# Performance work log

Measured on AMD Instinct MI355X. Metric: run time of the kernel, lower is better.

## Reference

```python
"""One inference step of a hybrid convolutional decoder trunk (parallel head groups).

Each layer: x -> RMSNorm -> ONE combined input projection (D_MODEL -> 5*GROUP_W columns) whose
columns are partitioned between two parallel head groups:
  group A (short gated conv, LFM2/Hymba style): yA = B * dwconv3(C * v)
  group B (Conformer conv module): u = GLU(p) -> causal depthwise conv (width 31, bias)
          -> LayerNorm over channels (per token) -> swish
concat(yA, yB) -> ONE output projection -> residual add; then RMSNorm -> SwiGLU FFN -> residual add.
Final RMSNorm.

Inputs:
  x_prompt     (BATCH, SEQ, D_MODEL)           new sequences, positions 0..SEQ-1
  x_sample     (DEC_BATCH, DEC_SEQ, D_MODEL)   new tokens at positions PAST_LEN..PAST_LEN+DEC_SEQ-1
  state_conv_a (DEPTH, DEC_BATCH, K_A-1, GROUP_W)  last K_A-1 inputs of the short-conv group's conv
  state_conv_b (DEPTH, DEC_BATCH, K_B-1, GROUP_W)  last K_B-1 inputs of the Conformer depthwise conv
  weights (stacked over DEPTH).
Outputs (tuple):
  y_prompt            (BATCH, SEQ, D_MODEL)
  y_sample            (DEC_BATCH, DEC_SEQ, D_MODEL)
  new_conv_a_prompt   (DEPTH, BATCH, K_A-1, GROUP_W)
  new_conv_b_prompt   (DEPTH, BATCH, K_B-1, GROUP_W)
  new_conv_a_sample   (DEPTH, DEC_BATCH, K_A-1, GROUP_W)
  new_conv_b_sample   (DEPTH, DEC_BATCH, K_B-1, GROUP_W)
"""
import jax, jax.numpy as jnp
from jax import lax

D_MODEL = 1024
BATCH = 8
SEQ = 2048
DEPTH = 1
DEC_BATCH = 128
DEC_SEQ = 8

MIX_W = D_MODEL
GROUP_W = MIX_W // 2
K_A = 3
K_B = 31
IN_COLS = 5 * GROUP_W
D_FF = ((8 * D_MODEL // 3 + 255) // 256) * 256
EPS = 1e-6


def rmsnorm(x, g):
    xf = x.astype(jnp.float32)
    r = xf * lax.rsqrt(jnp.mean(xf * xf, axis=-1, keepdims=True) + EPS)
    return (r * g.astype(jnp.float32)).astype(x.dtype)


def layernorm(x, g, b):
    xf = x.astype(jnp.float32)
    mu = jnp.mean(xf, axis=-1, keepdims=True)
    xc = xf - mu
    var = jnp.mean(xc * xc, axis=-1, keepdims=True)
    r = xc * lax.rsqrt(var + EPS) * g.astype(jnp.float32) + b.astype(jnp.float32)
    return r.astype(x.dtype)


def causal_dwconv(u, hist, w):
    """u (B,T,C), hist (B,K-1,C) previous inputs, w (K,C). Returns y (B,T,C), new hist (B,K-1,C)."""
    k, c = w.shape
    up = jnp.concatenate([hist.astype(u.dtype), u], axis=1)
    y = lax.conv_general_dilated(up, w.astype(u.dtype)[:, None, :], window_strides=(1,),
                                 padding='VALID', dimension_numbers=('NWC', 'WIO', 'NWC'),
                                 feature_group_count=c)
    return y, up[:, up.shape[1] - (k - 1):]


def layer(x, hist_a, hist_b, g_mix, w_in, conv_a_w, conv_b_w, conv_b_bias, ln_b_g, ln_b_b,
          w_out, g_ffn, w_gate, w_up, w_down):
    h = rmsnorm(x, g_mix)
    z = jnp.einsum('btd,dc->btc', h, w_in)
    b_gate, c_gate, v, glu_val, glu_gate = jnp.split(z, 5, axis=-1)
    conv_a, new_a = causal_dwconv(c_gate * v, hist_a, conv_a_w)
    y_a = b_gate * conv_a
    u_b = glu_val * jax.nn.sigmoid(glu_gate)
    conv_b, new_b = causal_dwconv(u_b, hist_b, conv_b_w)
    y_b = jax.nn.silu(layernorm(conv_b + conv_b_bias.astype(conv_b.dtype), ln_b_g, ln_b_b))
    x = x + jnp.einsum('btc,cd->btd', jnp.concatenate([y_a, y_b], axis=-1), w_out)
    h2 = rmsnorm(x, g_ffn)
    f = jax.nn.silu(jnp.einsum('btd,df->btf', h2, w_gate)) * jnp.einsum('btd,df->btf', h2, w_up)
    x = x + jnp.einsum('btf,fd->btd', f, w_down)
    return x, new_a, new_b


def setup_inputs(seed: int = 0) -> dict:
    key = jax.random.key(seed)
    ks = jax.random.split(key, 20)
    f32 = jnp.float32
    nrm = lambda k, s, sc: (jax.random.normal(k, s, f32) * sc).astype(f32)
    return {
        "x_prompt": nrm(ks[0], (BATCH, SEQ, D_MODEL), 1.0),
        "x_sample": nrm(ks[1], (DEC_BATCH, DEC_SEQ, D_MODEL), 1.0),
        "state_conv_a": nrm(ks[2], (DEPTH, DEC_BATCH, K_A - 1, GROUP_W), 1.0),
        "state_conv_b": nrm(ks[3], (DEPTH, DEC_BATCH, K_B - 1, GROUP_W), 1.0),
        "g_mix": 1.0 + nrm(ks[4], (DEPTH, D_MODEL), 0.1),
        "w_in": nrm(ks[5], (DEPTH, D_MODEL, IN_COLS), D_MODEL ** -0.5),
        "conv_a_w": nrm(ks[6], (DEPTH, K_A, GROUP_W), K_A ** -0.5),
        "conv_b_w": nrm(ks[7], (DEPTH, K_B, GROUP_W), K_B ** -0.5),
        "conv_b_bias": nrm(ks[8], (DEPTH, GROUP_W), 0.02),
        "ln_b_g": 1.0 + nrm(ks[9], (DEPTH, GROUP_W), 0.1),
        "ln_b_b": nrm(ks[10], (DEPTH, GROUP_W), 0.02),
        "w_out": nrm(ks[11], (DEPTH, MIX_W, D_MODEL), MIX_W ** -0.5),
        "g_ffn": 1.0 + nrm(ks[12], (DEPTH, D_MODEL), 0.1),
        "w_gate": nrm(ks[13], (DEPTH, D_MODEL, D_FF), D_MODEL ** -0.5),
        "w_up": nrm(ks[14], (DEPTH, D_MODEL, D_FF), D_MODEL ** -0.5),
        "w_down": nrm(ks[15], (DEPTH, D_FF, D_MODEL), D_FF ** -0.5),
        "g_final": 1.0 + nrm(ks[16], (D_MODEL,), 0.1),
    }


def reference(x_prompt, x_sample, state_conv_a, state_conv_b, g_mix, w_in, conv_a_w, conv_b_w,
              conv_b_bias, ln_b_g, ln_b_b, w_out, g_ffn, w_gate, w_up, w_down, g_final):
    xp, xs = x_prompt, x_sample
    bp = x_prompt.shape[0]
    pa, pb, sa, sb = [], [], [], []
    for l in range(DEPTH):
        params = (g_mix[l], w_in[l], conv_a_w[l], conv_b_w[l], conv_b_bias[l], ln_b_g[l], ln_b_b[l],
                  w_out[l], g_ffn[l], w_gate[l], w_up[l], w_down[l])
        za = jnp.zeros((bp, K_A - 1, GROUP_W), xp.dtype)
        zb = jnp.zeros((bp, K_B - 1, GROUP_W), xp.dtype)
        xp, npa, npb = layer(xp, za, zb, *params)
        xs, nsa, nsb = layer(xs, state_conv_a[l], state_conv_b[l], *params)
        pa.append(npa); pb.append(npb); sa.append(nsa); sb.append(nsb)
    y_prompt = rmsnorm(xp, g_final)
    y_sample = rmsnorm(xs, g_final)
    new_conv_a_prompt = jnp.stack(pa, axis=0)
    new_conv_b_prompt = jnp.stack(pb, axis=0)
    new_conv_a_sample = jnp.stack(sa, axis=0)
    new_conv_b_sample = jnp.stack(sb, axis=0)
    return (y_prompt, y_sample, new_conv_a_prompt, new_conv_b_prompt, new_conv_a_sample, new_conv_b_sample)
```

## Files before the change

kernel.hip:

```cpp
#include <hip/hip_runtime.h>
#include <cstdio>

#define LAS __attribute__((address_space(3)))
typedef unsigned short bf16_t;
typedef short bf16x8 __attribute__((ext_vector_type(8)));
typedef float f32x4 __attribute__((ext_vector_type(4)));
typedef float f32x2 __attribute__((ext_vector_type(2)));
typedef unsigned u32x4 __attribute__((ext_vector_type(4)));
typedef unsigned u32x2 __attribute__((ext_vector_type(2)));

constexpr int D = 1024, NP = 16384, NS = 1024, M = NP + NS;
constexpr int GW = 512, INC = 2560, FF = 2816, GU = 2 * FF;
constexpr int SEQ = 2048, NB = 8, DSEQ = 8, DB = 128, KA = 3, KB = 31;
constexpr float EPS = 1e-6f;
constexpr size_t O_Y = 0, O_NAP = (size_t)M * D, O_NBP = O_NAP + (size_t)NB * 2 * GW, O_NAS = O_NBP + (size_t)NB * 30 * GW, O_NBS = O_NAS + (size_t)DB * 2 * GW;
constexpr size_t WS_CTL = 0, CTL_BYTES = 16384;
constexpr size_t WS_WIN = WS_CTL + CTL_BYTES;
constexpr size_t WS_WOUT = WS_WIN + (size_t)INC * D * 2;
constexpr size_t WS_WGU = WS_WOUT + (size_t)D * D * 2;
constexpr size_t WS_WDN = WS_WGU + (size_t)GU * D * 2;
constexpr size_t WS_SS1 = WS_WDN + (size_t)D * FF * 2;
constexpr size_t WS_SS2 = WS_SS1 + (size_t)M * 16 * 4;
constexpr size_t WS_X1B = WS_SS2 + (size_t)M * 16 * 4;
constexpr size_t WS_R1 = WS_X1B + (size_t)M * D * 2;
constexpr size_t WS_H = WS_R1;
constexpr size_t WS_CV = WS_H + (size_t)M * D * 2;
constexpr size_t WS_BG = WS_CV + (size_t)M * GW * 2;
constexpr size_t WS_UB = WS_BG + (size_t)M * GW * 2;
constexpr size_t WS_YM = WS_UB + (size_t)M * GW * 2;
constexpr size_t WS_F = WS_R1;
constexpr size_t WS_END = WS_YM + (size_t)M * D * 2;
static_assert((size_t)M * FF * 2 <= WS_END - WS_R1, "F overlay");
static_assert(WS_END <= (size_t)256 * 1024 * 1024, "workspace");

constexpr int NTHREADS = 512, NWAVES = 8;
constexpr int LDS_BYTES = 144 * 1024, MISC_OFF = LDS_BYTES - 16;
constexpr int U_ROWS = 62, CB_OFF = U_ROWS * GW * 4;
static_assert(CB_OFF + 8 * GW * 4 <= MISC_OFF, "lds");

__device__ __forceinline__ unsigned cvt_pk_bf16(float lo, float hi) { unsigned r; asm volatile("v_cvt_pk_bf16_f32 %0, %1, %2" : "=v"(r) : "v"(lo), "v"(hi)); return r; }
__device__ __forceinline__ float bf_lo(unsigned w) { return __uint_as_float(w << 16); }
__device__ __forceinline__ float bf_hi(unsigned w) { return __uint_as_float(w & 0xffff0000u); }
__device__ __forceinline__ float sigmoidf_(float x) { return __builtin_amdgcn_rcpf(1.0f + __expf(-x)); }
__device__ __forceinline__ float wave_sum(float v) {
#pragma unroll
    for (int o = 1; o < 64; o <<= 1) v += __shfl_xor(v, o);
    return v;
}

#define XB_TMO      128
#define XB_XCNT(j)  (256  + 64 * (j))
#define XB_XSUB(j)  (1280 + 64 * (j))
#define XB_XGEN(j)  (2304 + 64 * (j))
#define XB_TOP      3328
#define XB_TOPGEN   3392
#define XCD_BAR_WORDS 3456
#define XB_SPIN_CAP (1u << 18)
static_assert(XCD_BAR_WORDS * 4 <= CTL_BYTES, "ctl");
__device__ __forceinline__ unsigned xb_ld(unsigned* p)              { return __hip_atomic_load(p, __ATOMIC_RELAXED, __HIP_MEMORY_SCOPE_AGENT); }
__device__ __forceinline__ unsigned xb_add(unsigned* p, unsigned v) { return __hip_atomic_fetch_add(p, v, __ATOMIC_RELAXED, __HIP_MEMORY_SCOPE_AGENT); }
__device__ __forceinline__ unsigned xb_xcc_id() { return (unsigned)__builtin_amdgcn_s_getreg((3 << 11) | 20) & 0xFu; }
#define XB_SPIN(cond, bar) do { unsigned _sp = 0; while (cond) { __builtin_amdgcn_s_sleep(1); \
    if ((++_sp & 255u) == 0u) { if (xb_ld(&(bar)[XB_TMO])) break; if (_sp > XB_SPIN_CAP) { atomicAdd(&(bar)[XB_TMO], 1u); break; } } } } while (0)
struct XcdBarrier { unsigned* bar; unsigned x; volatile LAS unsigned* st; };
__device__ __forceinline__ XcdBarrier xcd_barrier_post(unsigned* bar, volatile LAS unsigned* st) {
    XcdBarrier b; b.bar = bar; b.x = xb_xcc_id(); b.st = st;
    if (threadIdx.x == 0) (void)xb_add(&bar[XB_XCNT(b.x)], 1u);
    return b;
}
__device__ __forceinline__ void xcd_barrier_complete(unsigned* bar, unsigned x, unsigned& nloc, unsigned& nx) {
    const unsigned G = gridDim.x * gridDim.y * gridDim.z;
    unsigned sum, cnt, mine, sp = 0u;
    for (;;) {
        sum = 0u; cnt = 0u; mine = 0u;
#pragma unroll
        for (unsigned j = 0; j < 16; ++j) { const unsigned c = xb_ld(&bar[XB_XCNT(j)]); sum += c; cnt += (c > 0u) ? 1u : 0u; mine = (j == x) ? c : mine; }
        if (sum == G) break;
        __builtin_amdgcn_s_sleep(1);
        if ((++sp & 255u) == 0u) { if (xb_ld(&bar[XB_TMO])) break; if (sp > XB_SPIN_CAP) { atomicAdd(&bar[XB_TMO], 1u); break; } }
    }
    nloc = mine > 0u ? mine : 1u; nx = cnt > 0u ? cnt : 1u;
}
__device__ __forceinline__ void xcd_barrier(const XcdBarrier& b) {
    asm volatile("s_waitcnt vmcnt(0)" ::: "memory");
    __syncthreads();
    if (threadIdx.x == 0) {
        unsigned* bar = b.bar;
        __builtin_amdgcn_s_waitcnt(0);
        unsigned nloc = b.st[0], nx = b.st[1];
        if (nloc == 0u) { xcd_barrier_complete(bar, b.x, nloc, nx); b.st[0] = nloc; b.st[1] = nx; }
        const unsigned old = xb_add(&bar[XB_XSUB(b.x)], 1u);
        const unsigned gen = old / nloc;
        if (old + 1u == (gen + 1u) * nloc) {
            __builtin_amdgcn_fence(__ATOMIC_RELEASE, "agent");
            asm volatile("s_waitcnt vmcnt(0)" ::: "memory");
            const unsigned og = xb_add(&bar[XB_TOP], 1u);
            const unsigned tg = og / nx;
            if (og + 1u == (tg + 1u) * nx) xb_add(&bar[XB_TOPGEN], 1u);
            else XB_SPIN(xb_ld(&bar[XB_TOPGEN]) == tg, bar);
            __builtin_amdgcn_fence(__ATOMIC_ACQUIRE, "agent");
            xb_add(&bar[XB_XGEN(b.x)], 1u);
            asm volatile("s_waitcnt vmcnt(0)" ::: "memory");
        } else {
            XB_SPIN(xb_ld(&bar[XB_XGEN(b.x)]) == gen, bar);
            __builtin_amdgcn_fence(__ATOMIC_ACQUIRE, "agent");
            asm volatile("s_waitcnt vmcnt(0)" ::: "memory");
        }
    }
    __syncthreads();
}

namespace pg8 {
constexpr int BM = 256, BK = 64, HALF = 128, HTB = HALF * BK * 2, STAGE_BYTES = 8 * HTB, NXCD = 8, WGM = 8;
__host__ __device__ __forceinline__ int lds_byte(int r, int c) { const int st = (r >> 4) * 2 + (c >> 5), rr = r & 15, cc = c & 31, ob = rr * 64 + cc * 2; return st * 1024 + (ob ^ (((ob >> 9) & 1) << 5)); }
__host__ __device__ __forceinline__ void stage_rc(int b, int& R, int& C) { const int st = b / 1024, sb = b % 1024, swz = sb ^ (((sb >> 9) & 1) << 5); R = (st >> 1) * 16 + swz / 64; C = (st & 1) * 32 + (swz % 64) / 2; }
__host__ __device__ __forceinline__ int perm32(int rho) { const int n = rho >> 4, i = rho & 15; return 8 * (i >> 2) + 4 * n + (i & 3); }
struct Unit { int pm, pn; };
struct Gemm { const bf16_t* A; const bf16_t* Bt; int M, N, K; };
struct StaticOrder {
    int nM, nN, nwg, G, c;
    __host__ __device__ void init(int M_, int N_, int G_, int c_) { nM = M_ / BM; nN = N_ / BM; nwg = nM * nN; G = G_; c = c_; }
    __host__ __device__ bool next(int i, Unit& u) const {
        const long L = (long)i * G + c; if (L >= nwg) return false;
        int wgid = (int)L; { const int q = nwg / NXCD, r = nwg % NXCD, xcd = wgid % NXCD, off = wgid / NXCD; wgid = (xcd < r ? xcd * (q + 1) : r * (q + 1) + (xcd - r) * q) + off; }
        const int nig = WGM * nN, gid = wgid / nig, fm = gid * WGM, gsz = (nM - fm) < WGM ? (nM - fm) : WGM;
        u.pm = fm + ((wgid % nig) % gsz); u.pn = (wgid % nig) / gsz; return true;
    }
};
template <class Epi>
__device__ __forceinline__ void gemm_phase(LAS unsigned char* lds, const Gemm g, const StaticOrder& S, const Epi& E) {
    const int tid = threadIdx.x, wid = __builtin_amdgcn_readfirstlane(tid >> 6), lane = tid & 63, wr = wid >> 2, wc = wid & 3, fr = lane & 15, fq = lane >> 4;
    const int K = g.K, nt = K / BK;
    unsigned voffA[2], voffB[2];
#pragma unroll
    for (int i = 0; i < 2; ++i) { int R, C; stage_rc(tid * 16 + i * 8192, R, C); const int Rb = Epi::PERM ? ((R & ~31) + perm32(R & 31)) : R;
        voffA[i] = (unsigned)(R * K + C) * 2u; voffB[i] = (unsigned)(Rb * K + C) * 2u; }
    const size_t kstep = (size_t)(BK * 2);
    const size_t hstep = (size_t)HALF * K * 2;
    const size_t tstep = 2 * hstep;
    const unsigned ldsw = (unsigned)wid * 1024u;
    const int aoff = lds_byte(wr * 64 + fr, fq * 8), boff = lds_byte(wc * 32 + fr, fq * 8);
#define PG8_SA(b, h) (((b) * 2 + (h)) * HTB)
#define PG8_SB(b, h) ((4 + (b) * 2 + (h)) * HTB)
#define PG8_STAGE(bufoff, gbase, voff) do { _Pragma("unroll") for (int _i = 0; _i < 2; ++_i) \
        __builtin_amdgcn_global_load_lds((const unsigned*)((const char*)(gbase) + (voff)[_i]), (LAS unsigned*)(lds + (bufoff) + ldsw + _i * 8192), 16, 0, 0); } while (0)
#define PG8_LDA(dst, b, h) do { _Pragma("unroll") for (int m = 0; m < 4; ++m) _Pragma("unroll") for (int k = 0; k < 2; ++k) dst[m][k] = *(const LAS bf16x8*)(lds + PG8_SA(b, h) + aoff + m * 2048 + k * 1024); } while (0)
#define PG8_LDB(dst, b, h) do { _Pragma("unroll") for (int n = 0; n < 2; ++n) _Pragma("unroll") for (int k = 0; k < 2; ++k) dst[n][k] = *(const LAS bf16x8*)(lds + PG8_SB(b, h) + boff + n * 2048 + k * 1024); } while (0)
#define PG8_MMA(ai, bj, At, Bt) do { __builtin_amdgcn_s_setprio(1); _Pragma("unroll") for (int m = 0; m < 4; ++m) _Pragma("unroll") for (int n = 0; n < 2; ++n) _Pragma("unroll") for (int k = 0; k < 2; ++k) \
        acc[ai][bj][m][n] = __builtin_amdgcn_mfma_f32_16x16x32_bf16(Bt[n][k], At[m][k], acc[ai][bj][m][n], 0, 0, 0); __builtin_amdgcn_s_setprio(0); } while (0)
#define PG8_WAIT_V(n) asm volatile("s_waitcnt vmcnt(" #n ")" ::: "memory")
#define PG8_WAIT_L(n) asm volatile("s_waitcnt lgkmcnt(" #n ")" ::: "memory")
#define PG8_BAR __builtin_amdgcn_s_barrier()
#define PG8_SCHED __builtin_amdgcn_sched_barrier(0)
    Unit cur, nxt; int ui = 0;
    if (!S.next(0, cur)) return;
    f32x4 acc[2][2][4][2];
#pragma unroll
    for (int a = 0; a < 2; ++a)
#pragma unroll
        for (int b = 0; b < 2; ++b)
#pragma unroll
            for (int m = 0; m < 4; ++m)
#pragma unroll
                for (int n = 0; n < 2; ++n) acc[a][b][m][n] = (f32x4){0.f, 0.f, 0.f, 0.f};
    bf16x8 At[4][2], B0[2][2], B1[2][2];
    const char* cA = (const char*)g.A + (size_t)cur.pm * tstep; const char* cB = (const char*)g.Bt + (size_t)cur.pn * tstep;
    PG8_STAGE(PG8_SB(0, 0), cB, voffB); PG8_STAGE(PG8_SA(0, 0), cA, voffA); PG8_STAGE(PG8_SB(0, 1), cB + hstep, voffB); PG8_STAGE(PG8_SA(0, 1), cA + hstep, voffA);
    if (wr == 1) PG8_BAR;
    PG8_WAIT_V(4); PG8_BAR;
    PG8_STAGE(PG8_SB(1, 0), cB + kstep, voffB); PG8_STAGE(PG8_SA(1, 0), cA + kstep, voffA); PG8_STAGE(PG8_SB(1, 1), cB + hstep + kstep, voffB);
    PG8_WAIT_V(6); PG8_BAR;
    for (;;) {
        const bool has_next = S.next(ui + 1, nxt);
        const char* nA = has_next ? (const char*)g.A + (size_t)nxt.pm * tstep : cA; const char* nB = has_next ? (const char*)g.Bt + (size_t)nxt.pn * tstep : cB;
        for (int t = 0; t < nt; t += 2) {
            const bool last = (t == nt - 2);
            const char* a1 = cA + (size_t)(t + 1) * kstep;
            const char* a2 = last ? nA : cA + (size_t)(t + 2) * kstep; const char* b2 = last ? nB : cB + (size_t)(t + 2) * kstep;
            const char* a3 = a2 + kstep; const char* b3 = b2 + kstep;
            PG8_LDB(B0, 0, 0); PG8_SCHED; PG8_LDA(At, 0, 0); PG8_STAGE(PG8_SA(1, 1), a1 + hstep, voffA);
            PG8_WAIT_L(8); PG8_BAR; PG8_WAIT_L(0); PG8_MMA(0, 0, At, B0); PG8_BAR; PG8_SCHED;
            PG8_LDB(B1, 0, 1); PG8_STAGE(PG8_SB(0, 0), b2, voffB);
            PG8_BAR; PG8_WAIT_L(0); PG8_MMA(0, 1, At, B1); PG8_BAR;
            PG8_LDA(At, 0, 1); PG8_STAGE(PG8_SA(0, 0), a2, voffA);
            PG8_BAR; PG8_WAIT_L(0); PG8_MMA(1, 0, At, B0); PG8_BAR; PG8_SCHED;
            PG8_STAGE(PG8_SB(0, 1), b2 + hstep, voffB);
            PG8_WAIT_V(6); PG8_BAR; PG8_MMA(1, 1, At, B1); PG8_BAR;
            PG8_LDB(B0, 1, 0); PG8_SCHED; PG8_LDA(At, 1, 0); PG8_STAGE(PG8_SA(0, 1), a2 + hstep, voffA);
            PG8_WAIT_L(8); PG8_BAR; PG8_WAIT_L(0); PG8_MMA(0, 0, At, B0); PG8_BAR; PG8_SCHED;
            PG8_LDB(B1, 1, 1); PG8_STAGE(PG8_SB(1, 0), b3, voffB);
            PG8_BAR; PG8_WAIT_L(0); PG8_MMA(0, 1, At, B1); PG8_BAR;
            PG8_LDA(At, 1, 1); PG8_STAGE(PG8_SA(1, 0), a3, voffA);
            PG8_BAR; PG8_WAIT_L(0); PG8_MMA(1, 0, At, B0); PG8_BAR; PG8_SCHED;
            PG8_STAGE(PG8_SB(1, 1), b3 + hstep, voffB);
            PG8_WAIT_V(6); PG8_BAR; PG8_MMA(1, 1, At, B1); PG8_BAR;
        }
        E(acc, cur, wr, wc, fr, fq);
        if (!has_next) break;
#pragma unroll
        for (int a = 0; a < 2; ++a)
#pragma unroll
            for (int b = 0; b < 2; ++b)
#pragma unroll
                for (int m = 0; m < 4; ++m)
#pragma unroll
                    for (int n = 0; n < 2; ++n) acc[a][b][m][n] = (f32x4){0.f, 0.f, 0.f, 0.f};
        cur = nxt; cA = nA; cB = nB; ++ui;
    }
    PG8_WAIT_V(0);
    if (wr == 0) PG8_BAR;
    PG8_BAR;
#undef PG8_SA
#undef PG8_SB
#undef PG8_STAGE
#undef PG8_LDA
#undef PG8_LDB
#undef PG8_MMA
#undef PG8_WAIT_V
#undef PG8_WAIT_L
#undef PG8_BAR
#undef PG8_SCHED
}
}
using pg8::Unit; using pg8::HALF;

struct EpiIn {
    static constexpr bool PERM = true;
    bf16_t *CV, *BG, *UB;
    __device__ __forceinline__ void operator()(const f32x4 (&acc)[2][2][4][2], const Unit& u, int wr, int wc, int fr, int fq) const {
        const int row0 = u.pm * 256 + wr * 64 + fr;
        if (u.pn == 4 || u.pn == 5) {
            const int col0 = (u.pn - 4) * 256 + wc * 32 + 8 * fq;
#pragma unroll
            for (int ai = 0; ai < 2; ++ai)
#pragma unroll
                for (int m = 0; m < 4; ++m) { bf16_t* rowp = BG + (size_t)(row0 + ai * HALF + m * 16) * GW + col0;
#pragma unroll
                    for (int bj = 0; bj < 2; ++bj) { const f32x4 v0 = acc[ai][bj][m][0], v1 = acc[ai][bj][m][1];
                        u32x4 w; w.x = cvt_pk_bf16(v0[0], v0[1]); w.y = cvt_pk_bf16(v0[2], v0[3]); w.z = cvt_pk_bf16(v1[0], v1[1]); w.w = cvt_pk_bf16(v1[2], v1[3]);
                        *(u32x4*)(rowp + bj * HALF) = w; } }
        } else {
            const bool glu = u.pn >= 6; bf16_t* base = glu ? UB : CV; const int pq = glu ? u.pn - 6 : u.pn;
            const int col0 = pq * 128 + wc * 32 + 8 * fq;
#pragma unroll
            for (int ai = 0; ai < 2; ++ai)
#pragma unroll
                for (int m = 0; m < 4; ++m) { bf16_t* rowp = base + (size_t)(row0 + ai * HALF + m * 16) * GW + col0;
                    float o[8];
#pragma unroll
                    for (int n = 0; n < 2; ++n)
#pragma unroll
                        for (int j = 0; j < 4; ++j) { const float a = acc[ai][0][m][n][j], gt = acc[ai][1][m][n][j]; o[n * 4 + j] = glu ? a * sigmoidf_(gt) : a * gt; }
                    u32x4 w; w.x = cvt_pk_bf16(o[0], o[1]); w.y = cvt_pk_bf16(o[2], o[3]); w.z = cvt_pk_bf16(o[4], o[5]); w.w = cvt_pk_bf16(o[6], o[7]);
                    *(u32x4*)rowp = w; }
        }
    }
};
struct EpiOut {
    static constexpr bool PERM = true;
    const float *xp, *xs; bf16_t* X1B; float* SS;
    __device__ __forceinline__ void operator()(const f32x4 (&acc)[2][2][4][2], const Unit& u, int wr, int wc, int fr, int fq) const {
        const int row0 = u.pm * 256 + wr * 64 + fr, col0 = u.pn * 256 + wc * 32 + 8 * fq;
        const float* xb = (u.pm < NP / 256) ? xp : xs - (size_t)NP * D;
#pragma unroll
        for (int ai = 0; ai < 2; ++ai)
#pragma unroll
            for (int m = 0; m < 4; ++m) { const int row = row0 + ai * HALF + m * 16; const float* xr = xb + (size_t)row * D + col0; bf16_t* orow = X1B + (size_t)row * D + col0;
                float ss = 0.f;
#pragma unroll
                for (int bj = 0; bj < 2; ++bj) { const f32x4 x0 = *(const f32x4*)(xr + bj * HALF), x1 = *(const f32x4*)(xr + bj * HALF + 4);
                    const f32x4 v0 = acc[ai][bj][m][0] + x0, v1 = acc[ai][bj][m][1] + x1;
                    ss += (v0[0] * v0[0] + v0[1] * v0[1]) + (v0[2] * v0[2] + v0[3] * v0[3]) + (v1[0] * v1[0] + v1[1] * v1[1]) + (v1[2] * v1[2] + v1[3] * v1[3]);
                    u32x4 w; w.x = cvt_pk_bf16(v0[0], v0[1]); w.y = cvt_pk_bf16(v0[2], v0[3]); w.z = cvt_pk_bf16(v1[0], v1[1]); w.w = cvt_pk_bf16(v1[2], v1[3]);
                    *(u32x4*)(orow + bj * HALF) = w; }
                ss += __shfl_xor(ss, 16); ss += __shfl_xor(ss, 32);
                if (fq == 0) SS[(size_t)row * 16 + u.pn * 4 + wc] = ss;
                asm volatile("" ::: "memory"); }
    }
};
struct EpiGU {
    static constexpr bool PERM = true;
    const float* SS; bf16_t* F;
    __device__ __forceinline__ void operator()(const f32x4 (&acc)[2][2][4][2], const Unit& u, int wr, int wc, int fr, int fq) const {
        const int row0 = u.pm * 256 + wr * 64 + fr, col0 = u.pn * 128 + wc * 32 + 8 * fq;
#pragma unroll
        for (int ai = 0; ai < 2; ++ai)
#pragma unroll
            for (int m = 0; m < 4; ++m) { const int row = row0 + ai * HALF + m * 16; const f32x4* sp = (const f32x4*)(SS + (size_t)row * 16);
                const f32x4 s0 = sp[0], s1 = sp[1], s2 = sp[2], s3 = sp[3]; const f32x4 st = (s0 + s1) + (s2 + s3);
                const float r = __builtin_amdgcn_rsqf(((st[0] + st[1]) + (st[2] + st[3])) * (1.0f / D) + EPS);
                float o[8];
#pragma unroll
                for (int n = 0; n < 2; ++n)
#pragma unroll
                    for (int j = 0; j < 4; ++j) { const float gt = acc[ai][0][m][n][j] * r, up = acc[ai][1][m][n][j] * r; o[n * 4 + j] = gt * sigmoidf_(gt) * up; }
                u32x4 w; w.x = cvt_pk_bf16(o[0], o[1]); w.y = cvt_pk_bf16(o[2], o[3]); w.z = cvt_pk_bf16(o[4], o[5]); w.w = cvt_pk_bf16(o[6], o[7]);
                *(u32x4*)(F + (size_t)row * FF + col0) = w; }
    }
};
struct EpiDown {
    static constexpr bool PERM = true;
    const bf16_t* X1B; float* Y; float* SS;
    __device__ __forceinline__ void operator()(const f32x4 (&acc)[2][2][4][2], const Unit& u, int wr, int wc, int fr, int fq) const {
        const int row0 = u.pm * 256 + wr * 64 + fr, col0 = u.pn * 256 + wc * 32 + 8 * fq;
#pragma unroll
        for (int ai = 0; ai < 2; ++ai)
#pragma unroll
            for (int m = 0; m < 4; ++m) { const int row = row0 + ai * HALF + m * 16; const bf16_t* xr = X1B + (size_t)row * D + col0; float* orow = Y + (size_t)row * D + col0;
                float ss = 0.f;
#pragma unroll
                for (int bj = 0; bj < 2; ++bj) { const u32x4 xw = *(const u32x4*)(xr + bj * HALF);
                    const f32x4 x0 = {bf_lo(xw.x), bf_hi(xw.x), bf_lo(xw.y), bf_hi(xw.y)}, x1 = {bf_lo(xw.z), bf_hi(xw.z), bf_lo(xw.w), bf_hi(xw.w)};
                    const f32x4 v0 = acc[ai][bj][m][0] + x0, v1 = acc[ai][bj][m][1] + x1;
                    ss += (v0[0] * v0[0] + v0[1] * v0[1]) + (v0[2] * v0[2] + v0[3] * v0[3]) + (v1[0] * v1[0] + v1[1] * v1[1]) + (v1[2] * v1[2] + v1[3] * v1[3]);
                    *(f32x4*)(orow + bj * HALF) = v0; *(f32x4*)(orow + bj * HALF + 4) = v1; }
                ss += __shfl_xor(ss, 16); ss += __shfl_xor(ss, 32);
                if (fq == 0) SS[(size_t)row * 16 + u.pn * 4 + wc] = ss;
                asm volatile("" ::: "memory"); }
    }
};

struct Args {
    const float* in[17];
    float* out; unsigned char* ws;
};

__device__ __forceinline__ void p0_transpose_item(const float* W, int ldw, int col0, int k0, bf16_t* WT, int K, int drow0, const float* kscale, LAS float* scr, int lane) {
#pragma unroll 8
    for (int i = 0; i < 32; ++i) { const int kk = 2 * i + (lane >> 5); float v = W[(size_t)(k0 + kk) * ldw + col0 + (lane & 31)]; if (kscale) v *= kscale[k0 + kk]; scr[kk * 33 + (lane & 31)] = v; }
    asm volatile("s_waitcnt lgkmcnt(0)" ::: "memory");
    const int c = lane & 7;
#pragma unroll
    for (int j = 0; j < 4; ++j) { const int n = (lane >> 3) + 8 * j; const LAS float* s = scr + (8 * c) * 33 + n;
        u32x4 o; o.x = cvt_pk_bf16(s[0 * 33], s[1 * 33]); o.y = cvt_pk_bf16(s[2 * 33], s[3 * 33]); o.z = cvt_pk_bf16(s[4 * 33], s[5 * 33]); o.w = cvt_pk_bf16(s[6 * 33], s[7 * 33]);
        *(u32x4*)(WT + (size_t)(drow0 + n) * K + k0 + 8 * c) = o; }
    asm volatile("s_waitcnt lgkmcnt(0)" ::: "memory");
}
__device__ __forceinline__ const float* xrow_ptr(const float* xp, const float* xs, int m) { return m < NP ? xp + (size_t)m * D : xs + (size_t)(m - NP) * D; }

__device__ __forceinline__ void phase0(const Args& a, LAS unsigned char* lds, int wave, int lane) {
    LAS float* scr = (LAS float*)(lds + wave * 16384);
    const int gw = blockIdx.x * NWAVES + wave, NGW = gridDim.x * NWAVES;
    const float *w_in = a.in[5], *w_out = a.in[11], *g_ffn = a.in[12], *w_gate = a.in[13], *w_up = a.in[14], *w_down = a.in[15];
    bf16_t* WIN = (bf16_t*)(a.ws + WS_WIN); bf16_t* WOUT = (bf16_t*)(a.ws + WS_WOUT); bf16_t* WGU = (bf16_t*)(a.ws + WS_WGU); bf16_t* WDN = (bf16_t*)(a.ws + WS_WDN);
    constexpr int I_IN = (D / 64) * (INC / 32), I_OUT = (D / 64) * (D / 32), I_GU = (D / 64) * (GU / 32), I_DN = (FF / 64) * (D / 32);
    constexpr int NITEMS = I_IN + I_OUT + I_GU + I_DN;
    for (int it = gw; it < NITEMS; it += NGW) {
        int r = it;
        if (r < I_IN) { const int nblk = INC / 32, kb = r / nblk, R0 = (r % nblk) * 32;
            int col;
            if (R0 < 1024) { const int pn = R0 >> 8, w = R0 & 255; col = ((w < 128) ? 512 : 1024) + 128 * pn + (w & 127); }
            else if (R0 < 1536) col = R0 - 1024;
            else { const int q = R0 - 1536, pn = q >> 8, w = q & 255; col = ((w < 128) ? 1536 : 2048) + 128 * pn + (w & 127); }
            p0_transpose_item(w_in, INC, col, kb * 64, WIN, D, R0, nullptr, scr, lane); continue; }
        r -= I_IN;
        if (r < I_OUT) { const int nblk = D / 32, kb = r / nblk, R0 = (r % nblk) * 32; p0_transpose_item(w_out, D, R0, kb * 64, WOUT, D, R0, nullptr, scr, lane); continue; }
        r -= I_OUT;
        if (r < I_GU) { const int nblk = GU / 32, kb = r / nblk, R0 = (r % nblk) * 32; const int pn = R0 >> 8, w = R0 & 255;
            p0_transpose_item((w < 128) ? w_gate : w_up, FF, 128 * pn + (w & 127), kb * 64, WGU, D, R0, g_ffn, scr, lane); continue; }
        r -= I_GU;
        { const int nblk = D / 32, kb = r / nblk, R0 = (r % nblk) * 32; p0_transpose_item(w_down, D, R0, kb * 64, WDN, FF, R0, nullptr, scr, lane); }
    }
    const float* g_mix = a.in[4]; bf16_t* H = (bf16_t*)(a.ws + WS_H);
    f32x4 gm[4];
#pragma unroll
    for (int j = 0; j < 4; ++j) gm[j] = ((const f32x4*)g_mix)[lane + 64 * j];
    for (int m = gw; m < M; m += NGW) {
        const f32x4* xr = (const f32x4*)xrow_ptr(a.in[0], a.in[1], m) + lane;
        f32x4 v[4]; float s = 0.f;
#pragma unroll
        for (int j = 0; j < 4; ++j) { v[j] = xr[64 * j]; s += (v[j].x * v[j].x + v[j].y * v[j].y) + (v[j].z * v[j].z + v[j].w * v[j].w); }
        const float r = __builtin_amdgcn_rsqf(wave_sum(s) * (1.f / D) + EPS);
        u32x2* o8 = (u32x2*)(H + (size_t)m * D) + lane;
#pragma unroll
        for (int j = 0; j < 4; ++j) { u32x2 w; w.x = cvt_pk_bf16(v[j].x * r * gm[j].x, v[j].y * r * gm[j].y); w.y = cvt_pk_bf16(v[j].z * r * gm[j].z, v[j].w * r * gm[j].w); o8[64 * j] = w; }
    }
}

__device__ __forceinline__ void load8_bf16(const bf16_t* p, float (&v)[8]) {
    const u32x4 w = *(const u32x4*)p;
    v[0] = bf_lo(w.x); v[1] = bf_hi(w.x); v[2] = bf_lo(w.y); v[3] = bf_hi(w.y); v[4] = bf_lo(w.z); v[5] = bf_hi(w.z); v[6] = bf_lo(w.w); v[7] = bf_hi(w.w);
}
__device__ __forceinline__ void load8_f32(const float* p, float (&v)[8]) {
    const f32x4 a = *(const f32x4*)p, b = *(const f32x4*)(p + 4);
    v[0] = a.x; v[1] = a.y; v[2] = a.z; v[3] = a.w; v[4] = b.x; v[5] = b.y; v[6] = b.z; v[7] = b.w;
}
__device__ __forceinline__ void store8_f32(float* p, const float (&v)[8]) {
    *(f32x4*)p = (f32x4){v[0], v[1], v[2], v[3]}; *(f32x4*)(p + 4) = (f32x4){v[4], v[5], v[6], v[7]};
}
__device__ __forceinline__ void phase_conv(const Args& a, LAS unsigned char* lds, int wave, int lane) {
    const int tid = threadIdx.x;
    const float *state_a = a.in[2], *state_b = a.in[3], *conv_a_w = a.in[6], *conv_b_w = a.in[7], *conv_b_bias = a.in[8], *ln_g = a.in[9], *ln_b = a.in[10];
    const bf16_t* CV = (const bf16_t*)(a.ws + WS_CV); const bf16_t* BG = (const bf16_t*)(a.ws + WS_BG); const bf16_t* UB = (const bf16_t*)(a.ws + WS_UB);
    bf16_t* YM = (bf16_t*)(a.ws + WS_YM);
    LAS float* U = (LAS float*)lds; LAS float* CB = (LAS float*)(lds + CB_OFF);
    float wb[KB];
#pragma unroll
    for (int k = 0; k < KB; ++k) wb[k] = conv_b_w[k * GW + tid];
    const float bias = conv_b_bias[tid];
    const int c8 = (tid & 63) * 8, rsub = tid >> 6;
    for (int item = blockIdx.x; item < 640; item += gridDim.x) {
        int T, row0, pos0, L, seq; bool smp;
        if (item < 512) { seq = item >> 6; T = 32; pos0 = (item & 63) * 32; row0 = seq * SEQ + pos0; L = SEQ; smp = false; }
        else { seq = item - 512; T = 8; pos0 = 0; row0 = NP + seq * DSEQ; L = DSEQ; smp = true; }
        for (int s = rsub; s < T + 30; s += 8) { const int ts = pos0 - 30 + s; float v[8];
            if (ts >= 0) load8_bf16(UB + (size_t)(row0 - pos0 + ts) * GW + c8, v);
            else if (smp) load8_f32(state_b + ((size_t)seq * 30 + (30 + ts)) * GW + c8, v);
            else {
#pragma unroll
                for (int j = 0; j < 8; ++j) v[j] = 0.f; }
            *(LAS f32x4*)(U + s * GW + c8) = (f32x4){v[0], v[1], v[2], v[3]}; *(LAS f32x4*)(U + s * GW + c8 + 4) = (f32x4){v[4], v[5], v[6], v[7]}; }
        { float w0[8], w1[8], w2[8]; load8_f32(conv_a_w + c8, w0); load8_f32(conv_a_w + GW + c8, w1); load8_f32(conv_a_w + 2 * GW + c8, w2);
          for (int t = rsub; t < T; t += 8) { const int pos = pos0 + t, row = row0 + t; float c0[8], c1[8], c2[8], bg[8];
              load8_bf16(CV + (size_t)row * GW + c8, c0); load8_bf16(BG + (size_t)row * GW + c8, bg);
              if (pos >= 1) load8_bf16(CV + (size_t)(row - 1) * GW + c8, c1);
              else if (smp) load8_f32(state_a + ((size_t)seq * 2 + 1) * GW + c8, c1);
              else {
#pragma unroll
                  for (int j = 0; j < 8; ++j) c1[j] = 0.f; }
              if (pos >= 2) load8_bf16(CV + (size_t)(row - 2) * GW + c8, c2);
              else if (smp) load8_f32(state_a + ((size_t)seq * 2 + pos) * GW + c8, c2);
              else {
#pragma unroll
                  for (int j = 0; j < 8; ++j) c2[j] = 0.f; }
              float y[8];
#pragma unroll
              for (int j = 0; j < 8; ++j) y[j] = bg[j] * (w0[j] * c2[j] + w1[j] * c1[j] + w2[j] * c0[j]);
              u32x4 w; w.x = cvt_pk_bf16(y[0], y[1]); w.y = cvt_pk_bf16(y[2], y[3]); w.z = cvt_pk_bf16(y[4], y[5]); w.w = cvt_pk_bf16(y[6], y[7]);
              *(u32x4*)(YM + (size_t)row * D + c8) = w;
              if (pos >= L - 2) store8_f32(a.out + (smp ? O_NAS : O_NAP) + ((size_t)seq * 2 + (pos - (L - 2))) * GW + c8, c0);
          } }
        __syncthreads();
        for (int g = 0; g < T / 8; ++g) {
            float acc[8];
#pragma unroll
            for (int o = 0; o < 8; ++o) acc[o] = bias;
#pragma unroll
            for (int j = 0; j < 38; ++j) { const float v = U[(8 * g + j) * GW + tid];
#pragma unroll
                for (int o = 0; o < 8; ++o) { const int k = j - o; if (k >= 0 && k < KB) acc[o] += wb[k] * v; } }
#pragma unroll
            for (int o = 0; o < 8; ++o) CB[o * GW + tid] = acc[o];
            __syncthreads();
            { const f32x4 xa = *(const LAS f32x4*)(CB + wave * GW + lane * 8), xb = *(const LAS f32x4*)(CB + wave * GW + lane * 8 + 4);
              float x[8] = {xa.x, xa.y, xa.z, xa.w, xb.x, xb.y, xb.z, xb.w};
              float s = 0.f;
#pragma unroll
              for (int j = 0; j < 8; ++j) s += x[j];
              const float mean = wave_sum(s) * (1.f / GW); float q = 0.f;
#pragma unroll
              for (int j = 0; j < 8; ++j) { x[j] -= mean; q += x[j] * x[j]; }
              const float rstd = __builtin_amdgcn_rsqf(wave_sum(q) * (1.f / GW) + EPS);
              float gg[8], bb[8]; load8_f32(ln_g + lane * 8, gg); load8_f32(ln_b + lane * 8, bb);
              float y[8];
#pragma unroll
              for (int j = 0; j < 8; ++j) { const float z = x[j] * rstd * gg[j] + bb[j]; y[j] = z * sigmoidf_(z); }
              u32x4 w; w.x = cvt_pk_bf16(y[0], y[1]); w.y = cvt_pk_bf16(y[2], y[3]); w.z = cvt_pk_bf16(y[4], y[5]); w.w = cvt_pk_bf16(y[6], y[7]);
              *(u32x4*)(YM + (size_t)(row0 + 8 * g + wave) * D + GW + lane * 8) = w; }
            __syncthreads();
        }
        if (pos0 + T == L) {
            float* nb = a.out + (smp ? O_NBS : O_NBP) + (size_t)seq * 30 * GW;
            for (int i = rsub; i < 30; i += 8) { const f32x4 p = *(const LAS f32x4*)(U + (T + i) * GW + c8), q = *(const LAS f32x4*)(U + (T + i) * GW + c8 + 4);
                *(f32x4*)(nb + (size_t)i * GW + c8) = p; *(f32x4*)(nb + (size_t)i * GW + c8 + 4) = q; }
        }
        __syncthreads();
    }
}

__device__ __forceinline__ void phase_final(const Args& a, int wave, int lane) {
    const int gw = blockIdx.x * NWAVES + wave, NGW = gridDim.x * NWAVES;
    const float* g_final = a.in[16]; const float* SS2 = (const float*)(a.ws + WS_SS2);
    f32x4 gf[4];
#pragma unroll
    for (int j = 0; j < 4; ++j) gf[j] = ((const f32x4*)g_final)[lane + 64 * j];
    for (int m = gw; m < M; m += NGW) {
        const float sp = (lane < 16) ? SS2[(size_t)m * 16 + lane] : 0.f;
        const float r = __builtin_amdgcn_rsqf(wave_sum(sp) * (1.f / D) + EPS);
        f32x4* yr = (f32x4*)(a.out + O_Y + (size_t)m * D) + lane;
#pragma unroll
        for (int j = 0; j < 4; ++j) { f32x4 v = yr[64 * j]; v = v * r * gf[j]; yr[64 * j] = v; }
    }
}

__global__ void __launch_bounds__(NTHREADS, 2) fwd_megakernel(Args a) {
    extern __shared__ __attribute__((aligned(16))) unsigned char lds_raw[];
    LAS unsigned char* lds = (LAS unsigned char*)lds_raw;
    const int tid = threadIdx.x, lane = tid & 63, wave = __builtin_amdgcn_readfirstlane(tid >> 6);
    volatile LAS unsigned* misc = (volatile LAS unsigned*)(lds + MISC_OFF);
    if (tid < 4) misc[tid] = 0u;
    __syncthreads();
    XcdBarrier bar = xcd_barrier_post((unsigned*)(a.ws + WS_CTL), misc);

    phase0(a, lds, wave, lane);
    xcd_barrier(bar);
    {
        pg8::Gemm g{(const bf16_t*)(a.ws + WS_H), (const bf16_t*)(a.ws + WS_WIN), M, INC, D}; pg8::StaticOrder S; S.init(M, INC, gridDim.x, blockIdx.x);
        EpiIn E{(bf16_t*)(a.ws + WS_CV), (bf16_t*)(a.ws + WS_BG), (bf16_t*)(a.ws + WS_UB)};
        pg8::gemm_phase<EpiIn>(lds, g, S, E);
    }
    xcd_barrier(bar);
    phase_conv(a, lds, wave, lane);
    xcd_barrier(bar);
    {
        pg8::Gemm g{(const bf16_t*)(a.ws + WS_YM), (const bf16_t*)(a.ws + WS_WOUT), M, D, D}; pg8::StaticOrder S; S.init(M, D, gridDim.x, blockIdx.x);
        EpiOut E{a.in[0], a.in[1], (bf16_t*)(a.ws + WS_X1B), (float*)(a.ws + WS_SS1)};
        pg8::gemm_phase<EpiOut>(lds, g, S, E);
    }
    xcd_barrier(bar);
    {
        pg8::Gemm g{(const bf16_t*)(a.ws + WS_X1B), (const bf16_t*)(a.ws + WS_WGU), M, GU, D}; pg8::StaticOrder S; S.init(M, GU, gridDim.x, blockIdx.x);
        EpiGU E{(const float*)(a.ws + WS_SS1), (bf16_t*)(a.ws + WS_F)};
        pg8::gemm_phase<EpiGU>(lds, g, S, E);
    }
    xcd_barrier(bar);
    {
        pg8::Gemm g{(const bf16_t*)(a.ws + WS_F), (const bf16_t*)(a.ws + WS_WDN), M, D, FF}; pg8::StaticOrder S; S.init(M, D, gridDim.x, blockIdx.x);
        EpiDown E{(const bf16_t*)(a.ws + WS_X1B), a.out + O_Y, (float*)(a.ws + WS_SS2)};
        pg8::gemm_phase<EpiDown>(lds, g, S, E);
    }
    xcd_barrier(bar);
    phase_final(a, wave, lane);
}

extern "C" void kernel_launch(void* const* d_in, const int* in_sizes, int n_in, void* d_out, int out_size, void* d_ws, size_t ws_size, hipStream_t stream) {
    static int grid = 0;
    if (grid == 0) {
        if (n_in != 17 || ws_size < WS_END) { fprintf(stderr, "kernel_launch: unexpected n_in %d / ws %zu\n", n_in, ws_size); grid = -1; return; }
        int dev = 0, cus = 0, per_cu = 0;
        if (hipGetDevice(&dev) != hipSuccess || hipDeviceGetAttribute(&cus, hipDeviceAttributeMultiprocessorCount, dev) != hipSuccess) { grid = -1; return; }
        if (hipFuncSetAttribute((const void*)fwd_megakernel, hipFuncAttributeMaxDynamicSharedMemorySize, LDS_BYTES) != hipSuccess) { fprintf(stderr, "kernel_launch: hipFuncSetAttribute failed\n"); grid = -1; return; }
        if (hipOccupancyMaxActiveBlocksPerMultiprocessor(&per_cu, (const void*)fwd_megakernel, NTHREADS, LDS_BYTES) != hipSuccess || per_cu < 1) { fprintf(stderr, "kernel_launch: occupancy query says %d blocks per CU\n", per_cu); grid = -1; (void)hipGetLastError(); return; }
        grid = cus;
    }
    if (grid < 0) return;
    (void)hipMemsetAsync((char*)d_ws + WS_CTL, 0, CTL_BYTES, stream);
    Args a{};
    for (int i = 0; i < 17; ++i) a.in[i] = (const float*)d_in[i];
    a.out = (float*)d_out; a.ws = (unsigned char*)d_ws;
    hipLaunchKernelGGL(fwd_megakernel, dim3(grid), dim3(NTHREADS), LDS_BYTES, stream, a);
}
```

Baseline: 665.4 us.

## Split-K the decode rows of the down projection and reduce in final norm

The down-projection GEMM now gives the 1024 decode-token rows a split-K schedule: each work unit covers 4 K-tiles and writes fp32 partial results to slab buffers. The final phase sums the slabs with the residual and computes the RMS statistic for those rows. Prompt rows keep full-K tiles, and their sum of squares is now recomputed in the final pass instead of being stored from the epilogue. The goal is to fill the tail wave of the down GEMM with more, smaller units, at the cost of extra workspace traffic and a heavier final reduction. Repetition macros for profiling were also added, all set to 1.

```diff
diff --git a/kernel.hip b/kernel.hip
--- a/kernel.hip
+++ b/kernel.hip
@@ -2,6 +2,12 @@
 #include <cstdio>
 
 #define LAS __attribute__((address_space(3)))
+#define REP_P0 1
+#define REP_PB 1
+#define REP_GA 1
+#define REP_GC 1
+#define REP_GD 1
+#define REP_GE 1
 typedef unsigned short bf16_t;
 typedef short bf16x8 __attribute__((ext_vector_type(8)));
 typedef float f32x4 __attribute__((ext_vector_type(4)));
@@ -20,8 +26,7 @@
 constexpr size_t WS_WGU = WS_WOUT + (size_t)D * D * 2;
 constexpr size_t WS_WDN = WS_WGU + (size_t)GU * D * 2;
 constexpr size_t WS_SS1 = WS_WDN + (size_t)D * FF * 2;
-constexpr size_t WS_SS2 = WS_SS1 + (size_t)M * 16 * 4;
-constexpr size_t WS_X1B = WS_SS2 + (size_t)M * 16 * 4;
+constexpr size_t WS_X1B = WS_SS1 + (size_t)M * 16 * 4;
 constexpr size_t WS_R1 = WS_X1B + (size_t)M * D * 2;
 constexpr size_t WS_H = WS_R1;
 constexpr size_t WS_CV = WS_H + (size_t)M * D * 2;
@@ -29,8 +34,10 @@
 constexpr size_t WS_UB = WS_BG + (size_t)M * GW * 2;
 constexpr size_t WS_YM = WS_UB + (size_t)M * GW * 2;
 constexpr size_t WS_F = WS_R1;
-constexpr size_t WS_END = WS_YM + (size_t)M * D * 2;
-static_assert((size_t)M * FF * 2 <= WS_END - WS_R1, "F overlay");
+constexpr size_t WS_SLAB = WS_YM + (size_t)M * D * 2;
+constexpr size_t WS_END = WS_SLAB + (size_t)11 * NS * D * 4;
+static_assert((size_t)M * FF * 2 <= WS_SLAB - WS_R1, "F overlay");
+static_assert((FF / 64) % 4 == 0 && (FF / 64) / 4 == 11, "slab count");
 static_assert(WS_END <= (size_t)256 * 1024 * 1024, "workspace");
 
 constexpr int NTHREADS = 512, NWAVES = 8;
@@ -115,22 +122,35 @@
 __host__ __device__ __forceinline__ int lds_byte(int r, int c) { const int st = (r >> 4) * 2 + (c >> 5), rr = r & 15, cc = c & 31, ob = rr * 64 + cc * 2; return st * 1024 + (ob ^ (((ob >> 9) & 1) << 5)); }
 __host__ __device__ __forceinline__ void stage_rc(int b, int& R, int& C) { const int st = b / 1024, sb = b % 1024, swz = sb ^ (((sb >> 9) & 1) << 5); R = (st >> 1) * 16 + swz / 64; C = (st & 1) * 32 + (swz % 64) / 2; }
 __host__ __device__ __forceinline__ int perm32(int rho) { const int n = rho >> 4, i = rho & 15; return 8 * (i >> 2) + 4 * n + (i & 3); }
-struct Unit { int pm, pn; };
+struct Unit { int pm, pn, kt0, nt, sub; };
 struct Gemm { const bf16_t* A; const bf16_t* Bt; int M, N, K; };
 struct StaticOrder {
-    int nM, nN, nwg, G, c;
-    __host__ __device__ void init(int M_, int N_, int G_, int c_) { nM = M_ / BM; nN = N_ / BM; nwg = nM * nN; G = G_; c = c_; }
+    int nM, nN, nwg, G, c, rep, ntk;
+    __host__ __device__ void init(int M_, int N_, int K_, int G_, int c_, int rep_ = 1) { nM = M_ / BM; nN = N_ / BM; nwg = nM * nN; G = G_; c = c_; rep = rep_; ntk = K_ / BK; }
     __host__ __device__ bool next(int i, Unit& u) const {
+        if (rep > 1) { const int rounds = (nwg - c + G - 1) / G; if (i >= rounds * rep) return false; i = i % rounds; }
         const long L = (long)i * G + c; if (L >= nwg) return false;
         int wgid = (int)L; { const int q = nwg / NXCD, r = nwg % NXCD, xcd = wgid % NXCD, off = wgid / NXCD; wgid = (xcd < r ? xcd * (q + 1) : r * (q + 1) + (xcd - r) * q) + off; }
         const int nig = WGM * nN, gid = wgid / nig, fm = gid * WGM, gsz = (nM - fm) < WGM ? (nM - fm) : WGM;
-        u.pm = fm + ((wgid % nig) % gsz); u.pn = (wgid % nig) / gsz; return true;
-    }
-};
-template <class Epi>
-__device__ __forceinline__ void gemm_phase(LAS unsigned char* lds, const Gemm g, const StaticOrder& S, const Epi& E) {
+        u.pm = fm + ((wgid % nig) % gsz); u.pn = (wgid % nig) / gsz; u.kt0 = 0; u.nt = ntk; u.sub = 0; return true;
+    }
+};
+struct SplitOrder {
+    StaticOrder base; int nfull, nsub, nslice, pm0, nNs;
+    static constexpr int SUBK = 4;
+    __host__ __device__ void init(int Mfull, int Mtot, int N_, int K_, int G_, int c_) { base.init(Mfull, N_, K_, G_, c_); nfull = (base.nwg - c_ + G_ - 1) / G_; if (nfull < 0) nfull = 0;
+        nslice = (K_ / BK) / SUBK; nNs = N_ / BM; pm0 = Mfull / BM; nsub = ((Mtot - Mfull) / BM) * nNs * nslice; }
+    __host__ __device__ bool next(int i, Unit& u) const {
+        if (i < nfull) return base.next(i, u);
+        const long s = (long)(i - nfull) * base.G + base.c; if (s >= nsub) return false;
+        const int lu = (int)s / nslice, ks = (int)s % nslice;
+        u.pm = pm0 + lu / nNs; u.pn = lu % nNs; u.kt0 = ks * SUBK; u.nt = SUBK; u.sub = 1; return true;
+    }
+};
+template <class Epi, class Sched>
+__device__ __forceinline__ void gemm_phase(LAS unsigned char* lds, const Gemm g, const Sched& S, const Epi& E) {
     const int tid = threadIdx.x, wid = __builtin_amdgcn_readfirstlane(tid >> 6), lane = tid & 63, wr = wid >> 2, wc = wid & 3, fr = lane & 15, fq = lane >> 4;
-    const int K = g.K, nt = K / BK;
+    const int K = g.K;
     unsigned voffA[2], voffB[2];
 #pragma unroll
     for (int i = 0; i < 2; ++i) { int R, C; stage_rc(tid * 16 + i * 8192, R, C); const int Rb = Epi::PERM ? ((R & ~31) + perm32(R & 31)) : R;
@@ -164,7 +184,7 @@
 #pragma unroll
                 for (int n = 0; n < 2; ++n) acc[a][b][m][n] = (f32x4){0.f, 0.f, 0.f, 0.f};
     bf16x8 At[4][2], B0[2][2], B1[2][2];
-    const char* cA = (const char*)g.A + (size_t)cur.pm * tstep; const char* cB = (const char*)g.Bt + (size_t)cur.pn * tstep;
+    const char* cA = (const char*)g.A + (size_t)cur.pm * tstep + (size_t)cur.kt0 * kstep; const char* cB = (const char*)g.Bt + (size_t)cur.pn * tstep + (size_t)cur.kt0 * kstep;
     PG8_STAGE(PG8_SB(0, 0), cB, voffB); PG8_STAGE(PG8_SA(0, 0), cA, voffA); PG8_STAGE(PG8_SB(0, 1), cB + hstep, voffB); PG8_STAGE(PG8_SA(0, 1), cA + hstep, voffA);
     if (wr == 1) PG8_BAR;
     PG8_WAIT_V(4); PG8_BAR;
@@ -172,7 +192,8 @@
     PG8_WAIT_V(6); PG8_BAR;
     for (;;) {
         const bool has_next = S.next(ui + 1, nxt);
-        const char* nA = has_next ? (const char*)g.A + (size_t)nxt.pm * tstep : cA; const char* nB = has_next ? (const char*)g.Bt + (size_t)nxt.pn * tstep : cB;
+        const char* nA = has_next ? (const char*)g.A + (size_t)nxt.pm * tstep + (size_t)nxt.kt0 * kstep : cA; const char* nB = has_next ? (const char*)g.Bt + (size_t)nxt.pn * tstep + (size_t)nxt.kt0 * kstep : cB;
+        const int nt = cur.nt;
         for (int t = 0; t < nt; t += 2) {
             const bool last = (t == nt - 2);
             const char* a1 = cA + (size_t)(t + 1) * kstep;
@@ -300,22 +321,27 @@
 };
 struct EpiDown {
     static constexpr bool PERM = true;
-    const bf16_t* X1B; float* Y; float* SS;
+    const bf16_t* X1B; float* Y; float* SLAB;
     __device__ __forceinline__ void operator()(const f32x4 (&acc)[2][2][4][2], const Unit& u, int wr, int wc, int fr, int fq) const {
         const int row0 = u.pm * 256 + wr * 64 + fr, col0 = u.pn * 256 + wc * 32 + 8 * fq;
+        if (u.sub) {
+            float* sl = SLAB + (size_t)(u.kt0 / pg8::SplitOrder::SUBK) * NS * D - (size_t)NP * D;
+#pragma unroll
+            for (int ai = 0; ai < 2; ++ai)
+#pragma unroll
+                for (int m = 0; m < 4; ++m) { float* orow = sl + (size_t)(row0 + ai * HALF + m * 16) * D + col0;
+#pragma unroll
+                    for (int bj = 0; bj < 2; ++bj) { *(f32x4*)(orow + bj * HALF) = acc[ai][bj][m][0]; *(f32x4*)(orow + bj * HALF + 4) = acc[ai][bj][m][1]; } }
+            return;
+        }
 #pragma unroll
         for (int ai = 0; ai < 2; ++ai)
 #pragma unroll
             for (int m = 0; m < 4; ++m) { const int row = row0 + ai * HALF + m * 16; const bf16_t* xr = X1B + (size_t)row * D + col0; float* orow = Y + (size_t)row * D + col0;
-                float ss = 0.f;
 #pragma unroll
                 for (int bj = 0; bj < 2; ++bj) { const u32x4 xw = *(const u32x4*)(xr + bj * HALF);
                     const f32x4 x0 = {bf_lo(xw.x), bf_hi(xw.x), bf_lo(xw.y), bf_hi(xw.y)}, x1 = {bf_lo(xw.z), bf_hi(xw.z), bf_lo(xw.w), bf_hi(xw.w)};
-                    const f32x4 v0 = acc[ai][bj][m][0] + x0, v1 = acc[ai][bj][m][1] + x1;
-                    ss += (v0[0] * v0[0] + v0[1] * v0[1]) + (v0[2] * v0[2] + v0[3] * v0[3]) + (v1[0] * v1[0] + v1[1] * v1[1]) + (v1[2] * v1[2] + v1[3] * v1[3]);
-                    *(f32x4*)(orow + bj * HALF) = v0; *(f32x4*)(orow + bj * HALF + 4) = v1; }
-                ss += __shfl_xor(ss, 16); ss += __shfl_xor(ss, 32);
-                if (fq == 0) SS[(size_t)row * 16 + u.pn * 4 + wc] = ss;
+                    *(f32x4*)(orow + bj * HALF) = acc[ai][bj][m][0] + x0; *(f32x4*)(orow + bj * HALF + 4) = acc[ai][bj][m][1] + x1; }
                 asm volatile("" ::: "memory"); }
     }
 };
@@ -470,16 +496,35 @@
 
 __device__ __forceinline__ void phase_final(const Args& a, int wave, int lane) {
     const int gw = blockIdx.x * NWAVES + wave, NGW = gridDim.x * NWAVES;
-    const float* g_final = a.in[16]; const float* SS2 = (const float*)(a.ws + WS_SS2);
+    const float* g_final = a.in[16]; const float* SLAB = (const float*)(a.ws + WS_SLAB); const bf16_t* X1B = (const bf16_t*)(a.ws + WS_X1B);
     f32x4 gf[4];
 #pragma unroll
     for (int j = 0; j < 4; ++j) gf[j] = ((const f32x4*)g_final)[lane + 64 * j];
-    for (int m = gw; m < M; m += NGW) {
-        const float sp = (lane < 16) ? SS2[(size_t)m * 16 + lane] : 0.f;
-        const float r = __builtin_amdgcn_rsqf(wave_sum(sp) * (1.f / D) + EPS);
+    for (int ms = gw; ms < NS; ms += NGW) {
+        const int m = NP + ms; f32x4 v[4];
+        const u32x2* xr = (const u32x2*)(X1B + (size_t)m * D) + lane;
+#pragma unroll
+        for (int j = 0; j < 4; ++j) { const u32x2 w = xr[64 * j]; v[j] = (f32x4){bf_lo(w.x), bf_hi(w.x), bf_lo(w.y), bf_hi(w.y)}; }
+#pragma unroll
+        for (int ks = 0; ks < (FF / 64) / pg8::SplitOrder::SUBK; ++ks) { const f32x4* sr = (const f32x4*)(SLAB + ((size_t)ks * NS + ms) * D) + lane;
+#pragma unroll
+            for (int j = 0; j < 4; ++j) v[j] += sr[64 * j]; }
+        float s = 0.f;
+#pragma unroll
+        for (int j = 0; j < 4; ++j) s += (v[j].x * v[j].x + v[j].y * v[j].y) + (v[j].z * v[j].z + v[j].w * v[j].w);
+        const float r = __builtin_amdgcn_rsqf(wave_sum(s) * (1.f / D) + EPS);
         f32x4* yr = (f32x4*)(a.out + O_Y + (size_t)m * D) + lane;
 #pragma unroll
-        for (int j = 0; j < 4; ++j) { f32x4 v = yr[64 * j]; v = v * r * gf[j]; yr[64 * j] = v; }
+        for (int j = 0; j < 4; ++j) yr[64 * j] = v[j] * r * gf[j];
+    }
+    for (int m = gw; m < NP; m += NGW) {
+        f32x4* yr = (f32x4*)(a.out + O_Y + (size_t)m * D) + lane;
+        f32x4 v[4]; float s = 0.f;
+#pragma unroll
+        for (int j = 0; j < 4; ++j) { v[j] = yr[64 * j]; s += (v[j].x * v[j].x + v[j].y * v[j].y) + (v[j].z * v[j].z + v[j].w * v[j].w); }
+        const float r = __builtin_amdgcn_rsqf(wave_sum(s) * (1.f / D) + EPS);
+#pragma unroll
+        for (int j = 0; j < 4; ++j) yr[64 * j] = v[j] * r * gf[j];
     }
 }
 
@@ -492,32 +537,32 @@
     __syncthreads();
     XcdBarrier bar = xcd_barrier_post((unsigned*)(a.ws + WS_CTL), misc);
 
-    phase0(a, lds, wave, lane);
+    for (int rep = 0; rep < REP_P0; ++rep) phase0(a, lds, wave, lane);
     xcd_barrier(bar);
     {
-        pg8::Gemm g{(const bf16_t*)(a.ws + WS_H), (const bf16_t*)(a.ws + WS_WIN), M, INC, D}; pg8::StaticOrder S; S.init(M, INC, gridDim.x, blockIdx.x);
+        pg8::Gemm g{(const bf16_t*)(a.ws + WS_H), (const bf16_t*)(a.ws + WS_WIN), M, INC, D}; pg8::StaticOrder S; S.init(M, INC, D, gridDim.x, blockIdx.x, REP_GA);
         EpiIn E{(bf16_t*)(a.ws + WS_CV), (bf16_t*)(a.ws + WS_BG), (bf16_t*)(a.ws + WS_UB)};
-        pg8::gemm_phase<EpiIn>(lds, g, S, E);
+        pg8::gemm_phase<EpiIn, pg8::StaticOrder>(lds, g, S, E);
     }
     xcd_barrier(bar);
-    phase_conv(a, lds, wave, lane);
+    for (int rep = 0; rep < REP_PB; ++rep) phase_conv(a, lds, wave, lane);
     xcd_barrier(bar);
     {
-        pg8::Gemm g{(const bf16_t*)(a.ws + WS_YM), (const bf16_t*)(a.ws + WS_WOUT), M, D, D}; pg8::StaticOrder S; S.init(M, D, gridDim.x, blockIdx.x);
+        pg8::Gemm g{(const bf16_t*)(a.ws + WS_YM), (const bf16_t*)(a.ws + WS_WOUT), M, D, D}; pg8::StaticOrder S; S.init(M, D, D, gridDim.x, blockIdx.x, REP_GC);
         EpiOut E{a.in[0], a.in[1], (bf16_t*)(a.ws + WS_X1B), (float*)(a.ws + WS_SS1)};
-        pg8::gemm_phase<EpiOut>(lds, g, S, E);
+        pg8::gemm_phase<EpiOut, pg8::StaticOrder>(lds, g, S, E);
     }
     xcd_barrier(bar);
     {
-        pg8::Gemm g{(const bf16_t*)(a.ws + WS_X1B), (const bf16_t*)(a.ws + WS_WGU), M, GU, D}; pg8::StaticOrder S; S.init(M, GU, gridDim.x, blockIdx.x);
+        pg8::Gemm g{(const bf16_t*)(a.ws + WS_X1B), (const bf16_t*)(a.ws + WS_WGU), M, GU, D}; pg8::StaticOrder S; S.init(M, GU, D, gridDim.x, blockIdx.x, REP_GD);
         EpiGU E{(const float*)(a.ws + WS_SS1), (bf16_t*)(a.ws + WS_F)};
-        pg8::gemm_phase<EpiGU>(lds, g, S, E);
+        pg8::gemm_phase<EpiGU, pg8::StaticOrder>(lds, g, S, E);
     }
     xcd_barrier(bar);
     {
-        pg8::Gemm g{(const bf16_t*)(a.ws + WS_F), (const bf16_t*)(a.ws + WS_WDN), M, D, FF}; pg8::StaticOrder S; S.init(M, D, gridDim.x, blockIdx.x);
-        EpiDown E{(const bf16_t*)(a.ws + WS_X1B), a.out + O_Y, (float*)(a.ws + WS_SS2)};
-        pg8::gemm_phase<EpiDown>(lds, g, S, E);
+        pg8::Gemm g{(const bf16_t*)(a.ws + WS_F), (const bf16_t*)(a.ws + WS_WDN), M, D, FF}; pg8::SplitOrder S; S.init(NP, M, D, FF, gridDim.x, blockIdx.x);
+        EpiDown E{(const bf16_t*)(a.ws + WS_X1B), a.out + O_Y, (float*)(a.ws + WS_SLAB)};
+        pg8::gemm_phase<EpiDown, pg8::SplitOrder>(lds, g, S, E);
     }
     xcd_barrier(bar);
     phase_final(a, wave, lane);
```

Result: faster. 628.2 us (-5.6%).
